# Kernel optimization log

Measured on AMD Instinct MI355X. Metric: run time of the kernel, lower is better.

Reference implementation:

```python
"""Hybrid decoder block (Hymba-style parallel head groups): MLA + chunked GLA token mixers in one sandwich-normed, adaLN-conditioned mixing sub-layer, followed by a sandwich-normed, adaLN-conditioned SwiGLU FFN.

Inputs:
  x (BATCH, SEQ, D_MODEL) float32
  c (BATCH, D_MODEL) float32
  positions (BATCH, SEQ) int32
  per-layer parameters stacked over a leading DEPTH axis.
Output: (BATCH, SEQ, D_MODEL).
"""
import jax, jax.numpy as jnp
from jax import lax

D_MODEL = 2048
BATCH = 2
SEQ = 8192
DEPTH = 1

MLA_HEADS = 8
MLA_Q_RANK = 512
MLA_KV_RANK = 256
MLA_NOPE_DIM = 128
MLA_ROPE_DIM = 64
MLA_QK_DIM = MLA_NOPE_DIM + MLA_ROPE_DIM
MLA_V_DIM = 128
MLA_WIDTH = MLA_HEADS * MLA_V_DIM
ROPE_THETA = 10000.0
Q_BLOCK = 128
NEG_INF = -1e30

GLA_HEADS = 4
GLA_VALUE_DIM = D_MODEL // 2
GLA_KEY_DIM = GLA_VALUE_DIM // 2
GLA_HEAD_K = GLA_KEY_DIM // GLA_HEADS
GLA_HEAD_V = GLA_VALUE_DIM // GLA_HEADS
GLA_GATE_RANK = 16
GLA_GATE_TAU = 16.0
GLA_CHUNK = 64

MIX_WIDTH = MLA_WIDTH + GLA_VALUE_DIM
IN_SPLITS = (MLA_Q_RANK, MLA_KV_RANK, MLA_ROPE_DIM,
             GLA_KEY_DIM, GLA_KEY_DIM, GLA_VALUE_DIM, GLA_GATE_RANK, GLA_VALUE_DIM)
IN_COLS = sum(IN_SPLITS)

D_FF = -(-8 * D_MODEL // (3 * 256)) * 256
N_MOD = 6
RMS_EPS = 1e-6


def rms_norm(x, w, eps=RMS_EPS):
    xf = x.astype(jnp.float32)
    y = xf * lax.rsqrt(jnp.mean(xf * xf, axis=-1, keepdims=True) + eps)
    return (y * w.astype(jnp.float32)).astype(x.dtype)


def split_cols(z, sizes):
    out, start = [], 0
    for s in sizes:
        out.append(z[..., start:start + s])
        start += s
    return out


def rope_cos_sin(positions, dim):
    inv_freq = 1.0 / (ROPE_THETA ** (jnp.arange(0, dim, 2, dtype=jnp.float32) / dim))
    ang = positions.astype(jnp.float32)[..., None] * inv_freq
    return jnp.cos(ang), jnp.sin(ang)


def apply_rope(x, cos, sin):
    half = x.shape[-1] // 2
    x1 = x[..., :half].astype(jnp.float32)
    x2 = x[..., half:].astype(jnp.float32)
    out = jnp.concatenate([x1 * cos - x2 * sin, x2 * cos + x1 * sin], axis=-1)
    return out.astype(x.dtype)


def mla_mixer(c_q, c_kv, k_rope, positions, g_q, w_uq, g_kv, w_uk, w_uv):
    B, S, _ = c_q.shape
    H = MLA_HEADS
    q = (rms_norm(c_q, g_q) @ w_uq).reshape(B, S, H, MLA_QK_DIM)
    c_kv = rms_norm(c_kv, g_kv)
    k_nope = (c_kv @ w_uk).reshape(B, S, H, MLA_NOPE_DIM)
    v = (c_kv @ w_uv).reshape(B, S, H, MLA_V_DIM)
    cos, sin = rope_cos_sin(positions, MLA_ROPE_DIM)
    q_rope = apply_rope(q[..., MLA_NOPE_DIM:], cos[:, :, None, :], sin[:, :, None, :])
    k_rope = apply_rope(k_rope, cos, sin)
    q = jnp.concatenate([q[..., :MLA_NOPE_DIM], q_rope], axis=-1) * (MLA_QK_DIM ** -0.5)
    k = jnp.concatenate(
        [k_nope, jnp.broadcast_to(k_rope[:, :, None, :], (B, S, H, MLA_ROPE_DIM))], axis=-1)
    q = q.transpose(0, 2, 1, 3)
    k = k.transpose(0, 2, 1, 3)
    v = v.transpose(0, 2, 1, 3)
    nb = S // Q_BLOCK
    q_blocks = q.reshape(B, H, nb, Q_BLOCK, MLA_QK_DIM).transpose(2, 0, 1, 3, 4)
    k_pos = jnp.arange(S)

    def attend(args):
        q_blk, blk = args
        q_pos = blk * Q_BLOCK + jnp.arange(Q_BLOCK)
        s = jnp.einsum('bhqd,bhkd->bhqk', q_blk, k).astype(jnp.float32)
        s = jnp.where(k_pos[None, :] <= q_pos[:, None], s, NEG_INF)
        p = jax.nn.softmax(s, axis=-1).astype(v.dtype)
        return jnp.einsum('bhqk,bhkd->bhqd', p, v)

    o = lax.map(attend, (q_blocks, jnp.arange(nb)))
    return o.transpose(1, 0, 3, 2, 4).reshape(B, S, MLA_WIDTH)


def gla_mixer(q, k, v, a_lr, r, w_gate_up, b_gate, g_gla):
    B, S, _ = q.shape
    H, dk, dv, C = GLA_HEADS, GLA_HEAD_K, GLA_HEAD_V, GLA_CHUNK
    N = S // C
    f32 = jnp.float32
    log_a = jax.nn.log_sigmoid((a_lr @ w_gate_up + b_gate).astype(f32)) / GLA_GATE_TAU

    def chunked(t, d):
        return t.reshape(B, N, C, H, d).transpose(0, 3, 1, 2, 4).astype(f32)

    qc = chunked(q, dk) * (dk ** -0.5)
    kc = chunked(k, dk)
    vc = chunked(v, dv)
    bc = jnp.cumsum(chunked(log_a, dk), axis=3)
    b_last = bc[:, :, :, -1:, :]
    q_dec = qc * jnp.exp(bc)
    k_inv = kc * jnp.exp(-bc)
    k_dec = kc * jnp.exp(b_last - bc)
    causal = jnp.tril(jnp.ones((C, C), dtype=bool))
    attn = jnp.einsum('bhncd,bhnjd->bhncj', q_dec, k_inv)
    attn = jnp.where(causal, attn, 0.0)
    o_intra = jnp.einsum('bhncj,bhnjv->bhncv', attn, vc)
    d_state = jnp.einsum('bhncd,bhncv->bhndv', k_dec, vc)
    decay = jnp.exp(b_last[:, :, :, 0, :])

    def step(state, inp):
        q_n, ds_n, decay_n = inp
        o_n = jnp.einsum('bhcd,bhdv->bhcv', q_n, state)
        state = decay_n[..., None] * state + ds_n
        return state, o_n

    init = jnp.zeros((B, H, dk, dv), f32)
    _, o_inter = lax.scan(step, init, (jnp.moveaxis(q_dec, 2, 0),
                                       jnp.moveaxis(d_state, 2, 0),
                                       jnp.moveaxis(decay, 2, 0)))
    o = o_intra + jnp.moveaxis(o_inter, 0, 2)
    o = o.transpose(0, 2, 3, 1, 4).reshape(B, S, H, dv)
    o = rms_norm(o, g_gla) * jax.nn.silu(r.reshape(B, S, H, dv).astype(f32))
    return o.reshape(B, S, GLA_VALUE_DIM).astype(q.dtype)


def setup_inputs(seed: int = 0) -> dict:
    key = jax.random.key(seed)
    ks = jax.random.split(key, 24)
    f32 = jnp.float32
    L = DEPTH

    def nrm(k, shape, scale):
        return jax.random.normal(k, shape, f32) * scale

    def gain(k, shape):
        return 1.0 + 0.02 * jax.random.normal(k, shape, f32)

    offsets = jax.random.randint(ks[2], (BATCH, 1), 0, 4096, dtype=jnp.int32)
    positions = offsets + jnp.arange(SEQ, dtype=jnp.int32)[None, :]
    return {
        'x': nrm(ks[0], (BATCH, SEQ, D_MODEL), 1.0),
        'c': nrm(ks[1], (BATCH, D_MODEL), 1.0),
        'positions': positions,
        'w_ada': nrm(ks[3], (L, D_MODEL, N_MOD * D_MODEL), D_MODEL ** -0.5),
        'b_ada': nrm(ks[4], (L, N_MOD * D_MODEL), 0.01),
        'g_pre_mix': gain(ks[5], (L, D_MODEL)),
        'g_post_mix': gain(ks[6], (L, D_MODEL)),
        'w_in': nrm(ks[7], (L, D_MODEL, IN_COLS), D_MODEL ** -0.5),
        'g_q': gain(ks[8], (L, MLA_Q_RANK)),
        'w_uq': nrm(ks[9], (L, MLA_Q_RANK, MLA_HEADS * MLA_QK_DIM), MLA_Q_RANK ** -0.5),
        'g_kv': gain(ks[10], (L, MLA_KV_RANK)),
        'w_uk': nrm(ks[11], (L, MLA_KV_RANK, MLA_HEADS * MLA_NOPE_DIM), MLA_KV_RANK ** -0.5),
        'w_uv': nrm(ks[12], (L, MLA_KV_RANK, MLA_HEADS * MLA_V_DIM), MLA_KV_RANK ** -0.5),
        'w_gate_up': nrm(ks[13], (L, GLA_GATE_RANK, GLA_KEY_DIM), GLA_GATE_RANK ** -0.5),
        'b_gate': nrm(ks[14], (L, GLA_KEY_DIM), 0.1),
        'g_gla': gain(ks[15], (L, GLA_HEAD_V)),
        'w_out': nrm(ks[16], (L, MIX_WIDTH, D_MODEL), MIX_WIDTH ** -0.5),
        'g_pre_ffn': gain(ks[17], (L, D_MODEL)),
        'g_post_ffn': gain(ks[18], (L, D_MODEL)),
        'w_ffn_gate': nrm(ks[19], (L, D_MODEL, D_FF), D_MODEL ** -0.5),
        'w_ffn_up': nrm(ks[20], (L, D_MODEL, D_FF), D_MODEL ** -0.5),
        'w_ffn_down': nrm(ks[21], (L, D_FF, D_MODEL), D_FF ** -0.5),
    }


def reference(x, c, positions, w_ada, b_ada, g_pre_mix, g_post_mix, w_in, g_q, w_uq,
              g_kv, w_uk, w_uv, w_gate_up, b_gate, g_gla, w_out, g_pre_ffn, g_post_ffn,
              w_ffn_gate, w_ffn_up, w_ffn_down):
    for l in range(DEPTH):
        ada = jax.nn.silu(c) @ w_ada[l] + b_ada[l]
        shift_m, scale_m, gate_m, shift_f, scale_f, gate_f = [
            t[:, None, :] for t in jnp.split(ada, N_MOD, axis=-1)]

        h = rms_norm(x, g_pre_mix[l]) * (1.0 + scale_m) + shift_m
        z = h @ w_in[l]
        c_q, c_kv, k_rope, q_g, k_g, v_g, a_g, r_g = split_cols(z, IN_SPLITS)
        o_mla = mla_mixer(c_q, c_kv, k_rope, positions, g_q[l], w_uq[l],
                          g_kv[l], w_uk[l], w_uv[l])
        o_gla = gla_mixer(q_g, k_g, v_g, a_g, r_g, w_gate_up[l], b_gate[l], g_gla[l])
        o = jnp.concatenate([o_mla, o_gla], axis=-1) @ w_out[l]
        x = x + gate_m * rms_norm(o, g_post_mix[l])

        h = rms_norm(x, g_pre_ffn[l]) * (1.0 + scale_f) + shift_f
        f = (jax.nn.silu(h @ w_ffn_gate[l]) * (h @ w_ffn_up[l])) @ w_ffn_down[l]
        x = x + gate_f * rms_norm(f, g_post_ffn[l])
    return x
```

## Files before the change

kernel.hip:

```cpp
#include <hip/hip_runtime.h>
#include <hip/hip_cooperative_groups.h>
#include <cstdio>
#include <cstdint>
#include <cmath>
namespace cg = cooperative_groups;
namespace pg8 {
#define PG8_LAS __attribute__((address_space(3)))
typedef unsigned short bf16_t;
typedef short bf16x8 __attribute__((ext_vector_type(8)));
typedef float f32x4 __attribute__((ext_vector_type(4)));
typedef unsigned u32x4 __attribute__((ext_vector_type(4)));
constexpr int BM = 256, BK = 64, HALF = 128, HTB = HALF * BK * 2  , STAGE_BYTES = 8 * HTB, NXCD = 8, WGM = 8;

__host__ __device__ __forceinline__ int lds_byte(int r, int c) { const int st = (r >> 4) * 2 + (c >> 5), rr = r & 15, cc = c & 31, ob = rr * 64 + cc * 2; return st * 1024 + (ob ^ (((ob >> 9) & 1) << 5)); }
__host__ __device__ __forceinline__ void stage_rc(int b, int& R, int& C) { const int st = b / 1024, sb = b % 1024, swz = sb ^ (((sb >> 9) & 1) << 5); R = (st >> 1) * 16 + swz / 64; C = (st & 1) * 32 + (swz % 64) / 2; }
__host__ __device__ __forceinline__ int perm32(int rho) { const int n = rho >> 4, i = rho & 15; return 8 * (i >> 2) + 4 * n + (i & 3); }

struct Unit { int pm, pn; };
struct Gemm { const bf16_t* A; const bf16_t* Bt; int M, N, K, lda, ldb; };

struct StaticOrder {
    int nM, nN, nwg, G, c;
    __host__ __device__ void init(int M, int N, int G_, int c_) { nM = M / BM; nN = N / BM; nwg = nM * nN; G = G_; c = c_; }
    __host__ __device__ bool next(int i, Unit& u) const {
// ... 240 lines not shown
    3.77415847174197719e-03,
    2.83021958306233987e-03,
    2.12236527647776622e-03,
    1.59154943091895356e-03,
    1.19349370211248849e-03,
    8.94994016088910237e-04,
    6.71150830052272599e-04,
    5.03292121044870326e-04,
    3.77415847174197741e-04,
    2.83021958306233954e-04,
    2.12236527647776605e-04,
    1.59154943091895351e-04,
    1.19349370211248862e-04,
    8.94994016088910182e-05,
    6.71150830052272545e-05,
    5.03292121044870354e-05,
    3.77415847174197768e-05,
    2.83021958306233961e-05,
    2.12236527647776592e-05

};

struct Params {
    const float *x, *c; const int* pos; const float *w_ada, *b_ada, *g_pre_mix, *g_post_mix, *w_in, *g_q, *w_uq, *g_kv, *w_uk, *w_uv, *w_gate_up, *b_gate, *g_gla, *w_out, *g_pre_ffn, *g_post_ffn, *w_fg, *w_fu, *w_fd;
    float* out; unsigned char* ws;
};

__device__ __forceinline__ float bf2f(unsigned short u) { return __uint_as_float((unsigned)u << 16); }
__device__ __forceinline__ unsigned short f2bf(float f) { unsigned u = __float_as_uint(f); return (unsigned short)((u + 0x7fffu + ((u >> 16) & 1u)) >> 16); }
__device__ __forceinline__ unsigned pk2(float lo, float hi) { return pg8::cvtpk(lo, hi); }
__device__ __forceinline__ float wave_sum(float v) {
#pragma unroll
    for (int o = 1; o < 64; o <<= 1) v += __shfl_xor(v, o);
    return v;
}
__device__ __forceinline__ float silu_f(float v) { return v * __builtin_amdgcn_rcpf(1.0f + __expf(-v)); }
#define MFMA16(a, b, c) __builtin_amdgcn_mfma_f32_16x16x32_bf16((a), (b), (c), 0, 0, 0)

struct MapIn { const float* W;
    __device__ __forceinline__ const float* col(int n, int& ld) const { ld = 3920; int s;
        if (n < 768) s = n; else if (n < 1280) s = 832 + (n - 768); else if (n < 1792) s = 1344 + (n - 1280); else if (n < 2816) s = 1856 + (n - 1792);
        else if (n < 3840) s = 2896 + (n - 2816); else if (n < 3904) s = 768 + (n - 3840); else if (n < 3920) s = 2880 + (n - 3904); else return nullptr;
        return W + s; } };
struct MapUq { const float* W;
    __device__ __forceinline__ const float* col(int n, int& ld) const { ld = 1536; int s;
        if (n < 1024) s = (n >> 7) * 192 + (n & 127);
        else { const int mm = n - 1024, tile = mm >> 8, w = mm & 255, half = w >> 7, hh = (w & 127) >> 5, i = w & 31; s = (tile * 4 + hh) * 192 + 128 + half * 32 + i; }
        return W + s; } };
struct MapId { const float* W; int ldw;
    __device__ __forceinline__ const float* col(int n, int& ld) const { ld = ldw; return W + n; } };
struct MapGU { const float* Wg; const float* Wu;
    __device__ __forceinline__ const float* col(int n, int& ld) const { ld = DFF; const int tile = n >> 8, w = n & 255; return (w < 128) ? (Wg + tile * 128 + w) : (Wu + tile * 128 + (w - 128)); } };
template <class Map>
__device__ __forceinline__ void transpose_item(const Map& mp, const float* gain, int K, bf16_t* WT, LAS float* scr, int item, int nblk, int lane) {
    const int kb = item / nblk, nb = item % nblk, k0 = 64 * kb, n0 = 32 * nb;
    int ld; const float* src = mp.col(n0 + (lane & 31), ld);
#pragma unroll 8
    for (int i = 0; i < 32; ++i) { const int kk = 2 * i + (lane >> 5); float v = src ? src[(size_t)(k0 + kk) * ld] : 0.f; if (gain) v *= gain[k0 + kk]; scr[kk * 33 + (lane & 31)] = v; }
    asm volatile("s_waitcnt lgkmcnt(0)" ::: "memory");
    const int c = lane & 7;
#pragma unroll
    for (int j = 0; j < 4; ++j) { const int n = (lane >> 3) + 8 * j; const LAS float* s = scr + (8 * c) * 33 + n;
        u32x4 o; o.x = pk2(s[0 * 33], s[1 * 33]); o.y = pk2(s[2 * 33], s[3 * 33]); o.z = pk2(s[4 * 33], s[5 * 33]); o.w = pk2(s[6 * 33], s[7 * 33]);
        *(u32x4*)(WT + (size_t)(n0 + n) * K + k0 + 8 * c) = o; }
    asm volatile("s_waitcnt lgkmcnt(0)" ::: "memory");
}

__device__ __forceinline__ void p0_prologue(const Params& P, LAS unsigned char* lds, int G) {
    const int tid = threadIdx.x, lane = tid & 63, wave = tid >> 6;
    unsigned char* ws = P.ws;
    const int gw = wave * G + blockIdx.x, NGW = G * 8;
    float* adap = (float*)(ws + WS_ADAP);
    for (int it = gw; it < 48 * KS_ADA; it += NGW) {
        const int nc = it % 48, ks = it / 48, n0 = nc * 256 + lane * 4;
        f32x4 a0 = {0.f, 0.f, 0.f, 0.f}, a1 = {0.f, 0.f, 0.f, 0.f};
#pragma unroll 8
        for (int kk = 0; kk < 128; ++kk) { const int k = ks * 128 + kk; const f32x4 w = *(const f32x4*)(P.w_ada + (size_t)k * NADA + n0);
            const float s0 = silu_f(P.c[k]), s1 = silu_f(P.c[DM + k]); a0 += w * s0; a1 += w * s1; }
        *(f32x4*)(adap + (size_t)(ks * 2 + 0) * NADA + n0) = a0; *(f32x4*)(adap + (size_t)(ks * 2 + 1) * NADA + n0) = a1;
    }
    LAS float* scr = (LAS float*)(lds + wave * 16384);
    constexpr int I_IN = 32 * 128, I_UQ = 8 * 48, I_UK = 4 * 32, I_UV = 4 * 32, I_OUT = 32 * 64, I_GU = 32 * 352, I_D = 88 * 64;
    constexpr int NITEMS = I_IN + I_UQ + I_UK + I_UV + I_OUT + I_GU + I_D;
    for (int it = gw; it < NITEMS; it += NGW) {
        int r = it;
        if (r < I_IN) { transpose_item(MapIn{P.w_in}, nullptr, 2048, (bf16_t*)(ws + WS_WIN), scr, r, 128, lane); continue; } r -= I_IN;
        if (r < I_UQ) { transpose_item(MapUq{P.w_uq}, P.g_q, 512, (bf16_t*)(ws + WS_WUQ), scr, r, 48, lane); continue; } r -= I_UQ;
        if (r < I_UK) { transpose_item(MapId{P.w_uk, 1024}, P.g_kv, 256, (bf16_t*)(ws + WS_WUK), scr, r, 32, lane); continue; } r -= I_UK;
        if (r < I_UV) { transpose_item(MapId{P.w_uv, 1024}, P.g_kv, 256, (bf16_t*)(ws + WS_WUV), scr, r, 32, lane); continue; } r -= I_UV;
        if (r < I_OUT) { transpose_item(MapId{P.w_out, 2048}, nullptr, 2048, (bf16_t*)(ws + WS_WOUT), scr, r, 64, lane); continue; } r -= I_OUT;
        if (r < I_GU) { transpose_item(MapGU{P.w_fg, P.w_fu}, nullptr, 2048, (bf16_t*)(ws + WS_WGU), scr, r, 352, lane); continue; } r -= I_GU;
        transpose_item(MapId{P.w_fd, 2048}, nullptr, DFF, (bf16_t*)(ws + WS_WD), scr, r, 64, lane);
    }
    float* cs = (float*)(ws + WS_CS);
    for (int idx = blockIdx.x * NTHREADS + tid; idx < M * 32; idx += G * NTHREADS) {
        const int m = idx >> 5, i = idx & 31; const double rev = (double)P.pos[m] * INVF_REV[i]; const float fr = (float)(rev - floor(rev));
        cs[2 * idx] = __builtin_amdgcn_cosf(fr); cs[2 * idx + 1] = __builtin_amdgcn_sinf(fr);
    }
}

__device__ __forceinline__ void p1_rows(const Params& P, LAS unsigned char* lds, int G) {
    const int tid = threadIdx.x, lane = tid & 63, wave = tid >> 6;
    const float* adap = (const float*)(P.ws + WS_ADAP); float* ada = (float*)(P.ws + WS_ADA);
    LAS float* TA = (LAS float*)lds;
    LAS float* TC = TA + 2 * DM;
    for (int idx = tid; idx < 2 * DM; idx += NTHREADS) { const int b = idx >> 11, col = idx & (DM - 1);
        float sh = P.b_ada[col], sc = P.b_ada[DM + col];
        for (int ks = 0; ks < KS_ADA; ++ks) { sh += adap[(size_t)(ks * 2 + b) * NADA + col]; sc += adap[(size_t)(ks * 2 + b) * NADA + DM + col]; }
        TA[idx] = P.g_pre_mix[col] * (1.0f + sc); TC[idx] = sh; }
    for (int idx = blockIdx.x * NTHREADS + tid; idx < 2 * NADA; idx += G * NTHREADS) { const int b = idx / NADA, n = idx % NADA; float v = P.b_ada[n];
        for (int ks = 0; ks < KS_ADA; ++ks) v += adap[(size_t)(ks * 2 + b) * NADA + n];
        ada[idx] = v; }
    __syncthreads();
    bf16_t* XN = (bf16_t*)(P.ws + WS_XN);
    for (int m = blockIdx.x * 8 + wave; m < M; m += G * 8) {
        const int b = m >> 13; const f32x4* xr = (const f32x4*)(P.x + (size_t)m * DM) + lane;
        f32x4 v[8]; float ss = 0.f;
#pragma unroll
        for (int j = 0; j < 8; ++j) { v[j] = xr[64 * j]; ss += (v[j][0] * v[j][0] + v[j][1] * v[j][1]) + (v[j][2] * v[j][2] + v[j][3] * v[j][3]); }
        const float rstd = rsqrtf(wave_sum(ss) * (1.0f / DM) + RMS_EPS);
        u32x2* o = (u32x2*)(XN + (size_t)m * DM) + lane;
#pragma unroll
        for (int j = 0; j < 8; ++j) { const f32x4 a = *(const LAS f32x4*)(TA + b * DM + 256 * j + 4 * lane), c = *(const LAS f32x4*)(TC + b * DM + 256 * j + 4 * lane);
            const f32x4 h = v[j] * rstd * a + c; u32x2 w; w.x = pk2(h[0], h[1]); w.y = pk2(h[2], h[3]); o[64 * j] = w; }
    }
}
__device__ __forceinline__ void p2b_rows(const Params& P, int G) {
    const int tid = threadIdx.x, lane = tid & 63, wave = tid >> 6;
    const bf16_t* Z = (const bf16_t*)P.out; bf16_t* CQN = (bf16_t*)(P.ws + WS_CQN); bf16_t* CKVN = (bf16_t*)(P.ws + WS_CKVN);
    const float* cs = (const float*)(P.ws + WS_CS); bf16_t* KR = (bf16_t*)(P.ws + WS_KROPE);
    for (int m = blockIdx.x * 8 + wave; m < M; m += G * 8) {
        const bf16_t* zr = Z + (size_t)m * ZC;
        const u32x4 a = *(const u32x4*)(zr + ZO_CQ + 8 * lane); const u32x2 k = *(const u32x2*)(zr + ZO_CKV + 4 * lane);
        float s1 = 0.f, s2 = 0.f;
#pragma unroll
        for (int e = 0; e < 4; ++e) { const float lo = __uint_as_float(a[e] << 16), hi = __uint_as_float(a[e] & 0xffff0000u); s1 += lo * lo + hi * hi; }
#pragma unroll
        for (int e = 0; e < 2; ++e) { const float lo = __uint_as_float(k[e] << 16), hi = __uint_as_float(k[e] & 0xffff0000u); s2 += lo * lo + hi * hi; }
        s1 = wave_sum(s1); s2 = wave_sum(s2);
        const float r1 = rsqrtf(s1 * (1.0f / 512.0f) + RMS_EPS), r2 = rsqrtf(s2 * (1.0f / 256.0f) + RMS_EPS);
        { u32x4 w;
#pragma unroll
          for (int e = 0; e < 4; ++e) w[e] = pk2(__uint_as_float(a[e] << 16) * r1, __uint_as_float(a[e] & 0xffff0000u) * r1);
          *(u32x4*)(CQN + (size_t)m * 512 + 8 * lane) = w;
          u32x2 w2;
// ... 117 lines not shown
#pragma unroll
            for (int ks = 0; ks < 2; ++ks) acc = MFMA16(*(const LAS bf16x8*)(kdT + (16 * db + fr) * 72 + 32 * ks + 8 * fq), vf[ks], acc);
            u32x2 w; w.x = pk2(acc[0], acc[1]); w.y = pk2(acc[2], acc[3]);
            *(u32x2*)(DS + ((size_t)unit * 256 + 16 * vb + fr) * 128 + 16 * db + 4 * fq) = w; }
    }
    __syncthreads();
}
__device__ __forceinline__ void gla_scan(const Params& P, int G) {
    const bf16_t* DS = (const bf16_t*)(P.ws + WS_XN); bf16_t* ST = (bf16_t*)(P.ws + WS_ST); const float* decay_g = (const float*)(P.ws + WS_DECAY);
    for (int gid = blockIdx.x * NTHREADS + threadIdx.x; gid < 8 * 16384; gid += G * NTHREADS) {
        const int bh = gid >> 14, e2 = gid & 16383, d = (2 * e2) & 127;
        float s0 = 0.f, s1 = 0.f;
#pragma unroll 8
        for (int n = 0; n < 128; ++n) { const size_t unit = (size_t)bh * 128 + n;
            const unsigned w = *(const unsigned*)(DS + unit * 32768 + 2 * e2); const float d0 = decay_g[unit * 128 + d], d1 = decay_g[unit * 128 + d + 1];
            *(unsigned*)(ST + unit * 32768 + 2 * e2) = pk2(s0, s1);
            s0 = d0 * s0 + __uint_as_float(w << 16); s1 = d1 * s1 + __uint_as_float(w & 0xffff0000u); }
    }
}
__device__ __forceinline__ void gla_inter_unit(const Params& P, LAS unsigned char* lds, int unit) {
    const int tid = threadIdx.x, lane = tid & 63, wid = tid >> 6, fr = lane & 15, fq = lane >> 4;
    const int bh = unit >> 7, n = unit & 127, b = bh >> 2, h = bh & 3;
    const size_t t0 = (size_t)b * SEQ + 64 * n;
    const bf16_t* Z = (const bf16_t*)P.out; const bf16_t* qdec_g = (const bf16_t*)(P.ws + WS_QDEC); const bf16_t* OI = (const bf16_t*)(P.ws + WS_OI); const bf16_t* ST = (const bf16_t*)(P.ws + WS_ST);
    bf16_t* AO = (bf16_t*)(P.ws + WS_XN);
    LAS float* red = (LAS float*)lds;
    const int cb = wid & 3, vh = wid >> 2; const size_t trow = t0 + 16 * cb + fr;
    bf16x8 qf[4];
#pragma unroll
    for (int ks = 0; ks < 4; ++ks) qf[ks] = *(const bf16x8*)(qdec_g + ((size_t)unit * 64 + 16 * cb + fr) * 128 + 32 * ks + 8 * fq);
    f32x4 o[8]; float ss = 0.f;
#pragma unroll
    for (int vbi = 0; vbi < 8; ++vbi) { const int vb = vh * 8 + vbi; f32x4 acc = {0.f, 0.f, 0.f, 0.f};
#pragma unroll
        for (int ks = 0; ks < 4; ++ks) acc = MFMA16(*(const bf16x8*)(ST + ((size_t)unit * 256 + 16 * vb + fr) * 128 + 32 * ks + 8 * fq), qf[ks], acc);
        const u32x2 w = *(const u32x2*)(OI + trow * 1024 + 256 * h + 16 * vb + 4 * fq);
        acc[0] += __uint_as_float(w.x << 16); acc[1] += __uint_as_float(w.x & 0xffff0000u); acc[2] += __uint_as_float(w.y << 16); acc[3] += __uint_as_float(w.y & 0xffff0000u);
        o[vbi] = acc; ss += (acc[0] * acc[0] + acc[1] * acc[1]) + (acc[2] * acc[2] + acc[3] * acc[3]); }
    ss += __shfl_xor(ss, 16); ss += __shfl_xor(ss, 32);
    if (fq == 0) red[wid * 16 + fr] = ss;
    __syncthreads();
    const float tot = red[cb * 16 + fr] + red[(cb + 4) * 16 + fr];
    const float rstd = rsqrtf(tot * (1.0f / 256.0f) + RMS_EPS);
#pragma unroll
    for (int vbi = 0; vbi < 8; ++vbi) { const int vcol = 16 * (vh * 8 + vbi) + 4 * fq;
        const f32x4 g = *(const f32x4*)(P.g_gla + vcol); const u32x2 rw = *(const u32x2*)(Z + trow * ZC + ZO_RG + 256 * h + vcol);
        const float r0 = __uint_as_float(rw.x << 16), r1 = __uint_as_float(rw.x & 0xffff0000u), r2 = __uint_as_float(rw.y << 16), r3 = __uint_as_float(rw.y & 0xffff0000u);
        u32x2 w; w.x = pk2(o[vbi][0] * rstd * g[0] * silu_f(r0), o[vbi][1] * rstd * g[1] * silu_f(r1)); w.y = pk2(o[vbi][2] * rstd * g[2] * silu_f(r2), o[vbi][3] * rstd * g[3] * silu_f(r3));
        *(u32x2*)(AO + trow * DM + 1024 + 256 * h + vcol) = w; }
    __syncthreads();
}

constexpr int AT_KB = 64 * 400, AT_VB = 128 * 144, AT_BUF = AT_KB + AT_VB;
__device__ __forceinline__ void attn_unit(const Params& P, LAS unsigned char* lds, int bh, int qb) {
    const int tid = threadIdx.x, lane = tid & 63, wid = __builtin_amdgcn_readfirstlane(tid >> 6), fr = lane & 15, fq = lane >> 4;
    const int b = bh >> 3, h = bh & 7; const size_t rowb = (size_t)b * SEQ; const int q0 = qb * 256 + wid * 32;
    const bf16_t* Q = (const bf16_t*)(P.ws + WS_Q); const bf16_t* KN = (const bf16_t*)(P.ws + WS_KN); const bf16_t* KR = (const bf16_t*)(P.ws + WS_KROPE); const bf16_t* VT = (const bf16_t*)(P.ws + WS_VT);
    bf16_t* AO = (bf16_t*)(P.ws + WS_XN);
    bf16x8 qf[6][2];
#pragma unroll
    for (int qk = 0; qk < 2; ++qk) { const bf16_t* qp = Q + (rowb + q0 + 16 * qk + fr) * QC;
#pragma unroll
        for (int ks = 0; ks < 4; ++ks) qf[ks][qk] = *(const bf16x8*)(qp + 128 * h + 32 * ks + 8 * fq);
        qf[4][qk] = *(const bf16x8*)(qp + 1024 + (h >> 2) * 256 + (h & 3) * 32 + 8 * fq); qf[5][qk] = *(const bf16x8*)(qp + 1024 + (h >> 2) * 256 + 128 + (h & 3) * 32 + 8 * fq); }
    const int NT = (qb + 1) * 4;
    const bf16_t* KNh = KN + rowb * 1024 + 128 * h; const bf16_t* KRb = KR + rowb * 64; const bf16_t* VTh = VT + (size_t)(128 * h) * M + rowb;
#define AT_DMA(t, buf) do { int ln_ = lane; asm volatile("" : "+v"(ln_)); \
        _Pragma("unroll") for (int j_ = 0; j_ < 6; ++j_) { const int c_ = wid + 8 * j_; if (c_ < 43) { const int L_ = 1024 * c_ + 16 * ln_; const bf16_t* src_; \
            if (L_ < AT_KB) { const int row_ = L_ / 400, cb_ = L_ - row_ * 400; int pc_ = cb_ >> 4; if (pc_ >= 24) pc_ = 0; const size_t r_ = (size_t)(64 * (t) + row_); \
                src_ = (pc_ < 16) ? (KNh + r_ * 1024 + 8 * pc_) : (KRb + r_ * 64 + 8 * (pc_ - 16)); } \
            else { const int L2_ = L_ - AT_KB, dv_ = L2_ / 144, cb_ = L2_ - dv_ * 144; int pc_ = cb_ >> 4; if (pc_ >= 8) pc_ = 0; src_ = VTh + (size_t)dv_ * M + 64 * (t) + 8 * pc_; } \
            __builtin_amdgcn_global_load_lds((const unsigned*)src_, (LAS unsigned*)(lds + (buf) * AT_BUF + 1024 * c_), 16, 0, 0); } } } while (0)
    float mrow[2] = {-1e30f, -1e30f}, lrow[2] = {0.f, 0.f};
    f32x4 o[8][2];
#pragma unroll
    for (int dvb = 0; dvb < 8; ++dvb) { o[dvb][0] = (f32x4){0.f, 0.f, 0.f, 0.f}; o[dvb][1] = (f32x4){0.f, 0.f, 0.f, 0.f}; }
    AT_DMA(0, 0);
    asm volatile("s_waitcnt vmcnt(0)" ::: "memory"); __syncthreads();
#pragma clang loop unroll(disable)
    for (int t = 0; t < NT; ++t) {
        const int buf = t & 1; const bool more = (t + 1 < NT);
        if (more) AT_DMA(t + 1, buf ^ 1);
        const LAS unsigned char* Kl = lds + buf * AT_BUF; const LAS unsigned char* Vl = Kl + AT_KB;
#pragma unroll
        for (int hf = 0; hf < 2; ++hf) {
            const int kh = 64 * t + 32 * hf;
            if (kh <= q0) {
                f32x4 s[2][2];
#pragma unroll
                for (int kvb = 0; kvb < 2; ++kvb) { s[kvb][0] = (f32x4){0.f, 0.f, 0.f, 0.f}; s[kvb][1] = (f32x4){0.f, 0.f, 0.f, 0.f}; }
#pragma unroll
                for (int ks = 0; ks < 6; ++ks) {
#pragma unroll
                    for (int kvb = 0; kvb < 2; ++kvb) { const bf16x8 kf = *(const LAS bf16x8*)(Kl + (32 * hf + 16 * kvb + fr) * 400 + 64 * ks + 16 * fq);
                        s[kvb][0] = MFMA16(kf, qf[ks][0], s[kvb][0]); s[kvb][1] = MFMA16(kf, qf[ks][1], s[kvb][1]); }
                    if (ks & 1) __builtin_amdgcn_sched_barrier(0);
                }
                if (kh == q0) {
#pragma unroll
                    for (int kvb = 0; kvb < 2; ++kvb)
#pragma unroll
                        for (int qk = 0; qk < 2; ++qk)
#pragma unroll
                            for (int e = 0; e < 4; ++e) { const int kv = 16 * kvb + 4 * fq + e, q = 16 * qk + fr; if (kv > q) s[kvb][qk][e] = -INFINITY; }
                }
                bf16x8 pf[2];
#pragma unroll
                for (int qk = 0; qk < 2; ++qk) {
                    float mx = fmaxf(fmaxf(fmaxf(s[0][qk][0], s[0][qk][1]), fmaxf(s[0][qk][2], s[0][qk][3])), fmaxf(fmaxf(s[1][qk][0], s[1][qk][1]), fmaxf(s[1][qk][2], s[1][qk][3])));
                    mx = fmaxf(mx, __shfl_xor(mx, 16)); mx = fmaxf(mx, __shfl_xor(mx, 32));
                    const float mn = fmaxf(mrow[qk], mx), alpha = __builtin_amdgcn_exp2f(mrow[qk] - mn); mrow[qk] = mn;
                    float ps = 0.f;
#pragma unroll
                    for (int kvb = 0; kvb < 2; ++kvb)
#pragma unroll
                        for (int e = 0; e < 4; ++e) { const float p = __builtin_amdgcn_exp2f(s[kvb][qk][e] - mn); s[kvb][qk][e] = p; ps += p; }
                    lrow[qk] = lrow[qk] * alpha + ps;
#pragma unroll
                    for (int dvb = 0; dvb < 8; ++dvb) o[dvb][qk] *= alpha;
                    u32x4 w; w.x = pk2(s[0][qk][0], s[0][qk][1]); w.y = pk2(s[0][qk][2], s[0][qk][3]); w.z = pk2(s[1][qk][0], s[1][qk][1]); w.w = pk2(s[1][qk][2], s[1][qk][3]);
                    pf[qk] = __builtin_bit_cast(bf16x8, w);
                }
#pragma unroll
                for (int dvb = 0; dvb < 8; ++dvb) { const LAS unsigned char* vp = Vl + (16 * dvb + fr) * 144 + (32 * hf + 4 * fq) * 2;
                    const u32x2 lo = *(const LAS u32x2*)vp, hi = *(const LAS u32x2*)(vp + 32);
                    u32x4 w; w.x = lo.x; w.y = lo.y; w.z = hi.x; w.w = hi.y; const bf16x8 vf = __builtin_bit_cast(bf16x8, w);
                    o[dvb][0] = MFMA16(vf, pf[0], o[dvb][0]); o[dvb][1] = MFMA16(vf, pf[1], o[dvb][1]); if (dvb & 1) __builtin_amdgcn_sched_barrier(0); }
            }
        }
        asm volatile("s_waitcnt vmcnt(0)" ::: "memory"); __syncthreads();
    }
#pragma unroll
    for (int qk = 0; qk < 2; ++qk) { float l = lrow[qk]; l += __shfl_xor(l, 16); l += __shfl_xor(l, 32); const float rl = 1.0f / l;
        bf16_t* op = AO + (rowb + q0 + 16 * qk + fr) * DM + 128 * h + 4 * fq;
#pragma unroll
        for (int dvb = 0; dvb < 8; ++dvb) { u32x2 w; w.x = pk2(o[dvb][qk][0] * rl, o[dvb][qk][1] * rl); w.y = pk2(o[dvb][qk][2] * rl, o[dvb][qk][3] * rl); *(u32x2*)(op + 16 * dvb) = w; } }
#undef AT_DMA
}

#ifndef PHASES
#define PHASES 0xFFFF
#endif
#define PH(k) ((PHASES >> (k)) & 1)
__global__ void __launch_bounds__(NTHREADS, 2) hybrid_block_fwd(Params P) {
    extern __shared__ __attribute__((aligned(16))) unsigned char lds_raw[];
    LAS unsigned char* lds = (LAS unsigned char*)lds_raw;
    cg::grid_group grid = cg::this_grid();
    const int G = gridDim.x, bx = blockIdx.x;
    unsigned char* ws = P.ws;
    bf16_t* Zb = (bf16_t*)P.out;
    if (PH(0)) p0_prologue(P, lds, G);
    grid.sync();
    if (PH(1)) p1_rows(P, lds, G);
    grid.sync();
    if (PH(2)) { pg8::Gemm g{(const bf16_t*)(ws + WS_XN), (const bf16_t*)(ws + WS_WIN), M, ZC, DM, DM, DM}; pg8::StaticOrder S; S.init(M, ZC, G, bx);
      pg8::EpiPlain E{Zb, ZC}; pg8::gemm_phase<pg8::EpiPlain, pg8::StaticOrder, true, true>(lds, g, S, E); }
    grid.sync();
    if (PH(3)) p2b_rows(P, G);
    grid.sync();
    if (PH(4)) { pg8::Gemm g{(const bf16_t*)(ws + WS_CQN), (const bf16_t*)(ws + WS_WUQ), M, QC, 512, 512, 512}; pg8::StaticOrder S; S.init(M, QC, G, bx);
      pg8::EpiRowScaleRope E{(bf16_t*)(ws + WS_Q), QC, QSCALE, 4, (const float*)(ws + WS_CS)};
      pg8::gemm_phase<pg8::EpiRowScaleRope, pg8::StaticOrder, true, true>(lds, g, S, E); }
    if (PH(5)) { pg8::Gemm g{(const bf16_t*)(ws + WS_CKVN), (const bf16_t*)(ws + WS_WUK), M, 1024, 256, 256, 256}; pg8::StaticOrder S; S.init(M, 1024, G, bx);
      pg8::EpiPlain E{(bf16_t*)(ws + WS_KN), 1024}; pg8::gemm_phase<pg8::EpiPlain, pg8::StaticOrder, true, true>(lds, g, S, E); }
    if (PH(6)) { pg8::Gemm g{(const bf16_t*)(ws + WS_WUV), (const bf16_t*)(ws + WS_CKVN), 1024, M, 256, 256, 256}; pg8::StaticOrder S; S.init(1024, M, G, bx);
      pg8::EpiPlain E{(bf16_t*)(ws + WS_VT), M}; pg8::gemm_phase<pg8::EpiPlain, pg8::StaticOrder, true, true>(lds, g, S, E); }
    if (PH(7)) for (int u = bx; u < 1024; u += G) gla_intra_unit(P, lds, u);
    grid.sync();
    if (PH(8)) gla_scan(P, G);
    grid.sync();
    if (PH(9)) for (int u = bx; u < 1024; u += G) gla_inter_unit(P, lds, u);
    if (PH(10)) { const int vcu = (G % 8 == 0) ? (bx % 8) * (G / 8) + bx / 8 : bx;
      for (int p2 = 2 * vcu; p2 < 512; p2 += 2 * G) {
#pragma clang loop unroll(disable)
          for (int i2 = 0; i2 < 2; ++i2) { const int p = p2 >> 1, bh = p >> 4, s = p & 15; attn_unit(P, lds, bh, i2 ? s : 31 - s); } } }
    grid.sync();
    if (PH(11)) { pg8::Gemm g{(const bf16_t*)(ws + WS_XN), (const bf16_t*)(ws + WS_WOUT), M, DM, DM, DM, DM}; pg8::StaticOrder S; S.init(M, DM, G, bx);
      pg8::EpiPlain E{(bf16_t*)(ws + WS_O), DM}; pg8::gemm_phase<pg8::EpiPlain, pg8::StaticOrder, true, true>(lds, g, S, E); }
    grid.sync();
    if (PH(12)) p7_rows(P, lds, G);
    grid.sync();
    if (PH(13)) { pg8::Gemm g{(const bf16_t*)(ws + WS_XN), (const bf16_t*)(ws + WS_WGU), M, 2 * DFF, DM, DM, DM}; pg8::StaticOrder S; S.init(M, 2 * DFF, G, bx);
      pg8::EpiSwiGLU E{(bf16_t*)(ws + WS_ACT), DFF}; pg8::gemm_phase<pg8::EpiSwiGLU, pg8::StaticOrder, true, true>(lds, g, S, E); }
    grid.sync();
    if (PH(14)) { pg8::Gemm g{(const bf16_t*)(ws + WS_ACT), (const bf16_t*)(ws + WS_WD), M, DM, DFF, DFF, DFF}; pg8::StaticOrder S; S.init(M, DM, G, bx);
      pg8::EpiPlain E{(bf16_t*)(ws + WS_O), DM}; pg8::gemm_phase<pg8::EpiPlain, pg8::StaticOrder, true, true>(lds, g, S, E); }
    grid.sync();
    if (PH(15)) p10_rows(P, lds, G);
}

extern "C" void kernel_launch(void* const* d_in, const int* in_sizes, int n_in, void* d_out, int out_size, void* d_ws, size_t ws_size, hipStream_t stream) {
    static int grid = 0;
    if (grid == 0) {
        if (n_in != 22 || in_sizes[0] != M * DM || out_size != M * DM || ws_size < WS_END) { fprintf(stderr, "kernel_launch: unexpected shapes (n_in %d, in0 %d, out %d, ws %zu)\n", n_in, n_in > 0 ? in_sizes[0] : -1, out_size, ws_size); grid = -1; return; }
        int dev = 0, cus = 0, per_cu = 0;
        (void)hipGetDevice(&dev); (void)hipDeviceGetAttribute(&cus, hipDeviceAttributeMultiprocessorCount, dev);
        if (hipFuncSetAttribute((const void*)hybrid_block_fwd, hipFuncAttributeMaxDynamicSharedMemorySize, LDS_BYTES) != hipSuccess) { fprintf(stderr, "kernel_launch: hipFuncSetAttribute failed\n"); grid = -1; return; }
        if (hipOccupancyMaxActiveBlocksPerMultiprocessor(&per_cu, (const void*)hybrid_block_fwd, NTHREADS, LDS_BYTES) != hipSuccess || per_cu < 1) { fprintf(stderr, "kernel_launch: occupancy query failed (%d)\n", per_cu); (void)hipGetLastError(); grid = -1; return; }
        grid = cus;
    }
    if (grid < 0) return;
    Params p{};
    const float* const* fin = (const float* const*)d_in;
    p.x = fin[0]; p.c = fin[1]; p.pos = (const int*)d_in[2]; p.w_ada = fin[3]; p.b_ada = fin[4]; p.g_pre_mix = fin[5]; p.g_post_mix = fin[6]; p.w_in = fin[7]; p.g_q = fin[8]; p.w_uq = fin[9];
    p.g_kv = fin[10]; p.w_uk = fin[11]; p.w_uv = fin[12]; p.w_gate_up = fin[13]; p.b_gate = fin[14]; p.g_gla = fin[15]; p.w_out = fin[16]; p.g_pre_ffn = fin[17]; p.g_post_ffn = fin[18];
    p.w_fg = fin[19]; p.w_fu = fin[20]; p.w_fd = fin[21]; p.out = (float*)d_out; p.ws = (unsigned char*)d_ws;
    void* args[] = {&p};
    hipError_t e = hipLaunchCooperativeKernel((const void*)hybrid_block_fwd, dim3(grid), dim3(NTHREADS), args, LDS_BYTES, stream);
    if (e != hipSuccess) fprintf(stderr, "cooperative launch failed: %s (grid %d)\n", hipGetErrorString(e), grid);
}
```

Baseline: 2.621 ms.

## Vectorize weight transpose, merge attention half-tiles, add lazy softmax rescaling

The weight prologue transpose now drops the LDS scratch round-trip. Each lane loads 16 f32x4 rows directly and writes packed bf16 rows, over 64x64 tiles. The attention inner loop handles a full 64-key tile per step instead of two 32-key halves. It also skips the online-softmax rescale of the output accumulators unless the row max grows by more than a threshold, and removes the sched_barriers (now an empty macro). Repetition macros for profiling are added but default to 1. The lazy rescale can let exponent sums drift up to 2^8 before rescaling, which risks precision. The larger tile raises register pressure.

Result: faster. 2.411 ms (-8.0%).

```diff
diff --git a/kernel.hip b/kernel.hip
--- a/kernel.hip
+++ b/kernel.hip
@@ -316,18 +316,26 @@
 struct MapGU { const float* Wg; const float* Wu;
     __device__ __forceinline__ const float* col(int n, int& ld) const { ld = DFF; const int tile = n >> 8, w = n & 255; return (w < 128) ? (Wg + tile * 128 + w) : (Wu + tile * 128 + (w - 128)); } };
 template <class Map>
-__device__ __forceinline__ void transpose_item(const Map& mp, const float* gain, int K, bf16_t* WT, LAS float* scr, int item, int nblk, int lane) {
-    const int kb = item / nblk, nb = item % nblk, k0 = 64 * kb, n0 = 32 * nb;
-    int ld; const float* src = mp.col(n0 + (lane & 31), ld);
-#pragma unroll 8
-    for (int i = 0; i < 32; ++i) { const int kk = 2 * i + (lane >> 5); float v = src ? src[(size_t)(k0 + kk) * ld] : 0.f; if (gain) v *= gain[k0 + kk]; scr[kk * 33 + (lane & 31)] = v; }
-    asm volatile("s_waitcnt lgkmcnt(0)" ::: "memory");
-    const int c = lane & 7;
-#pragma unroll
-    for (int j = 0; j < 4; ++j) { const int n = (lane >> 3) + 8 * j; const LAS float* s = scr + (8 * c) * 33 + n;
-        u32x4 o; o.x = pk2(s[0 * 33], s[1 * 33]); o.y = pk2(s[2 * 33], s[3 * 33]); o.z = pk2(s[4 * 33], s[5 * 33]); o.w = pk2(s[6 * 33], s[7 * 33]);
-        *(u32x4*)(WT + (size_t)(n0 + n) * K + k0 + 8 * c) = o; }
-    asm volatile("s_waitcnt lgkmcnt(0)" ::: "memory");
+__device__ __forceinline__ void transpose_item(const Map& mp, const float* gain, int K, bf16_t* WT, int item, int nblk, int lane) {
+    const int kb = item / nblk, nb = item % nblk, k0 = 64 * kb, n0 = 64 * nb, kq = lane >> 4, nc = lane & 15;
+    int ld; const float* src = mp.col(n0 + 4 * nc, ld);
+    f32x4 v[16];
+    if (src) { src += (size_t)(k0 + 16 * kq) * ld;
+#pragma unroll
+        for (int i = 0; i < 16; ++i) v[i] = *(const f32x4*)(src + (size_t)i * ld);
+    } else {
+#pragma unroll
+        for (int i = 0; i < 16; ++i) v[i] = (f32x4){0.f, 0.f, 0.f, 0.f};
+    }
+    if (gain) {
+#pragma unroll
+        for (int i = 0; i < 16; ++i) v[i] *= gain[k0 + 16 * kq + i];
+    }
+#pragma unroll
+    for (int e = 0; e < 4; ++e) { bf16_t* dst = WT + (size_t)(n0 + 4 * nc + e) * K + k0 + 16 * kq;
+        u32x4 w0, w1; w0.x = pk2(v[0][e], v[1][e]); w0.y = pk2(v[2][e], v[3][e]); w0.z = pk2(v[4][e], v[5][e]); w0.w = pk2(v[6][e], v[7][e]);
+        w1.x = pk2(v[8][e], v[9][e]); w1.y = pk2(v[10][e], v[11][e]); w1.z = pk2(v[12][e], v[13][e]); w1.w = pk2(v[14][e], v[15][e]);
+        *(u32x4*)dst = w0; *(u32x4*)(dst + 8) = w1; }
 }
 
 __device__ __forceinline__ void p0_prologue(const Params& P, LAS unsigned char* lds, int G) {
@@ -338,23 +346,22 @@
     for (int it = gw; it < 48 * KS_ADA; it += NGW) {
         const int nc = it % 48, ks = it / 48, n0 = nc * 256 + lane * 4;
         f32x4 a0 = {0.f, 0.f, 0.f, 0.f}, a1 = {0.f, 0.f, 0.f, 0.f};
-#pragma unroll 8
+#pragma unroll 16
         for (int kk = 0; kk < 128; ++kk) { const int k = ks * 128 + kk; const f32x4 w = *(const f32x4*)(P.w_ada + (size_t)k * NADA + n0);
             const float s0 = silu_f(P.c[k]), s1 = silu_f(P.c[DM + k]); a0 += w * s0; a1 += w * s1; }
         *(f32x4*)(adap + (size_t)(ks * 2 + 0) * NADA + n0) = a0; *(f32x4*)(adap + (size_t)(ks * 2 + 1) * NADA + n0) = a1;
     }
-    LAS float* scr = (LAS float*)(lds + wave * 16384);
-    constexpr int I_IN = 32 * 128, I_UQ = 8 * 48, I_UK = 4 * 32, I_UV = 4 * 32, I_OUT = 32 * 64, I_GU = 32 * 352, I_D = 88 * 64;
+    constexpr int I_IN = 32 * 64, I_UQ = 8 * 24, I_UK = 4 * 16, I_UV = 4 * 16, I_OUT = 32 * 32, I_GU = 32 * 176, I_D = 88 * 32;
     constexpr int NITEMS = I_IN + I_UQ + I_UK + I_UV + I_OUT + I_GU + I_D;
     for (int it = gw; it < NITEMS; it += NGW) {
         int r = it;
-        if (r < I_IN) { transpose_item(MapIn{P.w_in}, nullptr, 2048, (bf16_t*)(ws + WS_WIN), scr, r, 128, lane); continue; } r -= I_IN;
-        if (r < I_UQ) { transpose_item(MapUq{P.w_uq}, P.g_q, 512, (bf16_t*)(ws + WS_WUQ), scr, r, 48, lane); continue; } r -= I_UQ;
-        if (r < I_UK) { transpose_item(MapId{P.w_uk, 1024}, P.g_kv, 256, (bf16_t*)(ws + WS_WUK), scr, r, 32, lane); continue; } r -= I_UK;
-        if (r < I_UV) { transpose_item(MapId{P.w_uv, 1024}, P.g_kv, 256, (bf16_t*)(ws + WS_WUV), scr, r, 32, lane); continue; } r -= I_UV;
-        if (r < I_OUT) { transpose_item(MapId{P.w_out, 2048}, nullptr, 2048, (bf16_t*)(ws + WS_WOUT), scr, r, 64, lane); continue; } r -= I_OUT;
-        if (r < I_GU) { transpose_item(MapGU{P.w_fg, P.w_fu}, nullptr, 2048, (bf16_t*)(ws + WS_WGU), scr, r, 352, lane); continue; } r -= I_GU;
-        transpose_item(MapId{P.w_fd, 2048}, nullptr, DFF, (bf16_t*)(ws + WS_WD), scr, r, 64, lane);
+        if (r < I_IN) { transpose_item(MapIn{P.w_in}, nullptr, 2048, (bf16_t*)(ws + WS_WIN), r, 64, lane); continue; } r -= I_IN;
+        if (r < I_UQ) { transpose_item(MapUq{P.w_uq}, P.g_q, 512, (bf16_t*)(ws + WS_WUQ), r, 24, lane); continue; } r -= I_UQ;
+        if (r < I_UK) { transpose_item(MapId{P.w_uk, 1024}, P.g_kv, 256, (bf16_t*)(ws + WS_WUK), r, 16, lane); continue; } r -= I_UK;
+        if (r < I_UV) { transpose_item(MapId{P.w_uv, 1024}, P.g_kv, 256, (bf16_t*)(ws + WS_WUV), r, 16, lane); continue; } r -= I_UV;
+        if (r < I_OUT) { transpose_item(MapId{P.w_out, 2048}, nullptr, 2048, (bf16_t*)(ws + WS_WOUT), r, 32, lane); continue; } r -= I_OUT;
+        if (r < I_GU) { transpose_item(MapGU{P.w_fg, P.w_fu}, nullptr, 2048, (bf16_t*)(ws + WS_WGU), r, 176, lane); continue; } r -= I_GU;
+        transpose_item(MapId{P.w_fd, 2048}, nullptr, DFF, (bf16_t*)(ws + WS_WD), r, 32, lane);
     }
     float* cs = (float*)(ws + WS_CS);
     for (int idx = blockIdx.x * NTHREADS + tid; idx < M * 32; idx += G * NTHREADS) {
@@ -578,6 +585,10 @@
 }
 
 constexpr int AT_KB = 64 * 400, AT_VB = 128 * 144, AT_BUF = AT_KB + AT_VB;
+constexpr float AT_THR = 8.0f;
+#ifndef AT_SCHED
+#define AT_SCHED
+#endif
 __device__ __forceinline__ void attn_unit(const Params& P, LAS unsigned char* lds, int bh, int qb) {
     const int tid = threadIdx.x, lane = tid & 63, wid = __builtin_amdgcn_readfirstlane(tid >> 6), fr = lane & 15, fq = lane >> 4;
     const int b = bh >> 3, h = bh & 7; const size_t rowb = (size_t)b * SEQ; const int q0 = qb * 256 + wid * 32;
@@ -608,50 +619,57 @@
         const int buf = t & 1; const bool more = (t + 1 < NT);
         if (more) AT_DMA(t + 1, buf ^ 1);
         const LAS unsigned char* Kl = lds + buf * AT_BUF; const LAS unsigned char* Vl = Kl + AT_KB;
-#pragma unroll
-        for (int hf = 0; hf < 2; ++hf) {
-            const int kh = 64 * t + 32 * hf;
-            if (kh <= q0) {
-                f32x4 s[2][2];
-#pragma unroll
-                for (int kvb = 0; kvb < 2; ++kvb) { s[kvb][0] = (f32x4){0.f, 0.f, 0.f, 0.f}; s[kvb][1] = (f32x4){0.f, 0.f, 0.f, 0.f}; }
-#pragma unroll
-                for (int ks = 0; ks < 6; ++ks) {
-#pragma unroll
-                    for (int kvb = 0; kvb < 2; ++kvb) { const bf16x8 kf = *(const LAS bf16x8*)(Kl + (32 * hf + 16 * kvb + fr) * 400 + 64 * ks + 16 * fq);
-                        s[kvb][0] = MFMA16(kf, qf[ks][0], s[kvb][0]); s[kvb][1] = MFMA16(kf, qf[ks][1], s[kvb][1]); }
-                    if (ks & 1) __builtin_amdgcn_sched_barrier(0);
-                }
-                if (kh == q0) {
-#pragma unroll
-                    for (int kvb = 0; kvb < 2; ++kvb)
-#pragma unroll
-                        for (int qk = 0; qk < 2; ++qk)
-#pragma unroll
-                            for (int e = 0; e < 4; ++e) { const int kv = 16 * kvb + 4 * fq + e, q = 16 * qk + fr; if (kv > q) s[kvb][qk][e] = -INFINITY; }
-                }
-                bf16x8 pf[2];
-#pragma unroll
-                for (int qk = 0; qk < 2; ++qk) {
-                    float mx = fmaxf(fmaxf(fmaxf(s[0][qk][0], s[0][qk][1]), fmaxf(s[0][qk][2], s[0][qk][3])), fmaxf(fmaxf(s[1][qk][0], s[1][qk][1]), fmaxf(s[1][qk][2], s[1][qk][3])));
-                    mx = fmaxf(mx, __shfl_xor(mx, 16)); mx = fmaxf(mx, __shfl_xor(mx, 32));
-                    const float mn = fmaxf(mrow[qk], mx), alpha = __builtin_amdgcn_exp2f(mrow[qk] - mn); mrow[qk] = mn;
-                    float ps = 0.f;
-#pragma unroll
-                    for (int kvb = 0; kvb < 2; ++kvb)
-#pragma unroll
-                        for (int e = 0; e < 4; ++e) { const float p = __builtin_amdgcn_exp2f(s[kvb][qk][e] - mn); s[kvb][qk][e] = p; ps += p; }
-                    lrow[qk] = lrow[qk] * alpha + ps;
-#pragma unroll
-                    for (int dvb = 0; dvb < 8; ++dvb) o[dvb][qk] *= alpha;
-                    u32x4 w; w.x = pk2(s[0][qk][0], s[0][qk][1]); w.y = pk2(s[0][qk][2], s[0][qk][3]); w.z = pk2(s[1][qk][0], s[1][qk][1]); w.w = pk2(s[1][qk][2], s[1][qk][3]);
-                    pf[qk] = __builtin_bit_cast(bf16x8, w);
-                }
-#pragma unroll
-                for (int dvb = 0; dvb < 8; ++dvb) { const LAS unsigned char* vp = Vl + (16 * dvb + fr) * 144 + (32 * hf + 4 * fq) * 2;
+        const int k0 = 64 * t;
+        if (k0 <= q0) {
+            f32x4 s[4][2];
+#pragma unroll
+            for (int kvb = 0; kvb < 4; ++kvb) { s[kvb][0] = (f32x4){0.f, 0.f, 0.f, 0.f}; s[kvb][1] = (f32x4){0.f, 0.f, 0.f, 0.f}; }
+#pragma unroll
+            for (int ks = 0; ks < 6; ++ks) {
+#pragma unroll
+                for (int kvb = 0; kvb < 4; ++kvb) { const bf16x8 kf = *(const LAS bf16x8*)(Kl + (16 * kvb + fr) * 400 + 64 * ks + 16 * fq);
+                    s[kvb][0] = MFMA16(kf, qf[ks][0], s[kvb][0]); s[kvb][1] = MFMA16(kf, qf[ks][1], s[kvb][1]); }
+                AT_SCHED;
+            }
+            if (k0 + 63 > q0) {
+#pragma unroll
+                for (int kvb = 0; kvb < 4; ++kvb)
+#pragma unroll
+                    for (int qk = 0; qk < 2; ++qk)
+#pragma unroll
+                        for (int e = 0; e < 4; ++e) { const int kv = k0 + 16 * kvb + 4 * fq + e, q = q0 + 16 * qk + fr; if (kv > q) s[kvb][qk][e] = -INFINITY; }
+            }
+            float mx[2];
+#pragma unroll
+            for (int qk = 0; qk < 2; ++qk) { float m_ = fmaxf(fmaxf(s[0][qk][0], s[0][qk][1]), fmaxf(s[0][qk][2], s[0][qk][3]));
+#pragma unroll
+                for (int kvb = 1; kvb < 4; ++kvb) m_ = fmaxf(m_, fmaxf(fmaxf(s[kvb][qk][0], s[kvb][qk][1]), fmaxf(s[kvb][qk][2], s[kvb][qk][3])));
+                m_ = fmaxf(m_, __shfl_xor(m_, 16)); m_ = fmaxf(m_, __shfl_xor(m_, 32)); mx[qk] = m_; }
+            if (__any((mx[0] > mrow[0] + AT_THR) || (mx[1] > mrow[1] + AT_THR))) {
+#pragma unroll
+                for (int qk = 0; qk < 2; ++qk) { const float mn = fmaxf(mrow[qk], mx[qk]), alpha = __builtin_amdgcn_exp2f(mrow[qk] - mn); mrow[qk] = mn; lrow[qk] *= alpha;
+#pragma unroll
+                    for (int dvb = 0; dvb < 8; ++dvb) o[dvb][qk] *= alpha; }
+            }
+            bf16x8 pf[2][2];
+#pragma unroll
+            for (int qk = 0; qk < 2; ++qk) { float ps = 0.f; const float mn = mrow[qk];
+#pragma unroll
+                for (int kvb = 0; kvb < 4; ++kvb)
+#pragma unroll
+                    for (int e = 0; e < 4; ++e) { const float p = __builtin_amdgcn_exp2f(s[kvb][qk][e] - mn); s[kvb][qk][e] = p; ps += p; }
+                lrow[qk] += ps;
+#pragma unroll
+                for (int s2 = 0; s2 < 2; ++s2) { u32x4 w; w.x = pk2(s[2 * s2][qk][0], s[2 * s2][qk][1]); w.y = pk2(s[2 * s2][qk][2], s[2 * s2][qk][3]);
+                    w.z = pk2(s[2 * s2 + 1][qk][0], s[2 * s2 + 1][qk][1]); w.w = pk2(s[2 * s2 + 1][qk][2], s[2 * s2 + 1][qk][3]); pf[s2][qk] = __builtin_bit_cast(bf16x8, w); } }
+#pragma unroll
+            for (int s2 = 0; s2 < 2; ++s2) {
+#pragma unroll
+                for (int dvb = 0; dvb < 8; ++dvb) { const LAS unsigned char* vp = Vl + (16 * dvb + fr) * 144 + (32 * s2 + 4 * fq) * 2;
                     const u32x2 lo = *(const LAS u32x2*)vp, hi = *(const LAS u32x2*)(vp + 32);
                     u32x4 w; w.x = lo.x; w.y = lo.y; w.z = hi.x; w.w = hi.y; const bf16x8 vf = __builtin_bit_cast(bf16x8, w);
-                    o[dvb][0] = MFMA16(vf, pf[0], o[dvb][0]); o[dvb][1] = MFMA16(vf, pf[1], o[dvb][1]); if (dvb & 1) __builtin_amdgcn_sched_barrier(0); }
+                    o[dvb][0] = MFMA16(vf, pf[s2][0], o[dvb][0]); o[dvb][1] = MFMA16(vf, pf[s2][1], o[dvb][1]); }
+                AT_SCHED;
             }
         }
         asm volatile("s_waitcnt vmcnt(0)" ::: "memory"); __syncthreads();
@@ -668,6 +686,15 @@
 #define PHASES 0xFFFF
 #endif
 #define PH(k) ((PHASES >> (k)) & 1)
+#ifndef REP_ATT
+#define REP_ATT 1
+#endif
+#ifndef REP_P0
+#define REP_P0 1
+#endif
+#ifndef REP_GLA
+#define REP_GLA 1
+#endif
 __global__ void __launch_bounds__(NTHREADS, 2) hybrid_block_fwd(Params P) {
     extern __shared__ __attribute__((aligned(16))) unsigned char lds_raw[];
     LAS unsigned char* lds = (LAS unsigned char*)lds_raw;
@@ -675,7 +702,7 @@
     const int G = gridDim.x, bx = blockIdx.x;
     unsigned char* ws = P.ws;
     bf16_t* Zb = (bf16_t*)P.out;
-    if (PH(0)) p0_prologue(P, lds, G);
+    if (PH(0)) for (int rep = 0; rep < REP_P0; ++rep) p0_prologue(P, lds, G);
     grid.sync();
     if (PH(1)) p1_rows(P, lds, G);
     grid.sync();
@@ -691,13 +718,13 @@
       pg8::EpiPlain E{(bf16_t*)(ws + WS_KN), 1024}; pg8::gemm_phase<pg8::EpiPlain, pg8::StaticOrder, true, true>(lds, g, S, E); }
     if (PH(6)) { pg8::Gemm g{(const bf16_t*)(ws + WS_WUV), (const bf16_t*)(ws + WS_CKVN), 1024, M, 256, 256, 256}; pg8::StaticOrder S; S.init(1024, M, G, bx);
       pg8::EpiPlain E{(bf16_t*)(ws + WS_VT), M}; pg8::gemm_phase<pg8::EpiPlain, pg8::StaticOrder, true, true>(lds, g, S, E); }
-    if (PH(7)) for (int u = bx; u < 1024; u += G) gla_intra_unit(P, lds, u);
+    if (PH(7)) for (int rep = 0; rep < REP_GLA; ++rep) for (int u = bx; u < 1024; u += G) gla_intra_unit(P, lds, u);
     grid.sync();
     if (PH(8)) gla_scan(P, G);
     grid.sync();
     if (PH(9)) for (int u = bx; u < 1024; u += G) gla_inter_unit(P, lds, u);
     if (PH(10)) { const int vcu = (G % 8 == 0) ? (bx % 8) * (G / 8) + bx / 8 : bx;
-      for (int p2 = 2 * vcu; p2 < 512; p2 += 2 * G) {
+      for (int rep = 0; rep < REP_ATT; ++rep) for (int p2 = 2 * vcu; p2 < 512; p2 += 2 * G) {
 #pragma clang loop unroll(disable)
           for (int i2 = 0; i2 < 2; ++i2) { const int p = p2 >> 1, bh = p >> 4, s = p & 15; attn_unit(P, lds, bh, i2 ? s : 31 - s); } } }
     grid.sync();
```
